# Performance work log

Measured on AMD Instinct MI355X. Metric: run time of the kernel, lower is better.

Reference implementation:

```python
import math
import jax
import jax.numpy as jnp
from jax import lax

D_MODEL = 1024
BATCH = 4
SEQ = 4096
DEPTH = 4
DEC_BATCH = 32
DEC_SEQ = 8
PAST_LEN = 8192
PAGE_SIZE = 128

N_A_LAYERS = DEPTH // 2
N_B_LAYERS = DEPTH - N_A_LAYERS
CONV_W = 3
D_FF = 2816
N_HEADS = 16
HEAD_DIM = D_MODEL // N_HEADS
N_KV = 4
HPG = N_HEADS // N_KV
ROPE_DIM = HEAD_DIM // 4
ROPE_THETA = 500000.0
L_CMP = 32
L_SEL = 64
N_SEL = 16
WINDOW = 512
CMP_HIDDEN = 4 * HEAD_DIM
Q_BLOCK = 64
N_KV_ENTRIES = 4
N_WIN_ENTRIES = 2
EPS = 1e-6
NEG = -1e30
TINY = 1e-30
FORCE_SCORE = 1e4
POS_PAD = -(1 << 30)


def rmsnorm(x, g):
    xf = x.astype(jnp.float32)
    y = xf * lax.rsqrt(jnp.mean(xf * xf, axis=-1, keepdims=True) + EPS)
    return (y * g.astype(jnp.float32)).astype(x.dtype)


def swiglu(x, w_in, w_out):
    g, u = jnp.split(x @ w_in, 2, axis=-1)
    return (jax.nn.silu(g) * u) @ w_out


def partial_rope(x, pos):
    half = ROPE_DIM // 2
    inv_freq = ROPE_THETA ** (-jnp.arange(half, dtype=jnp.float32) / half)
    ang = pos.astype(jnp.float32)[:, None] * inv_freq[None, :]
    cos = jnp.cos(ang)[:, None, :]
    sin = jnp.sin(ang)[:, None, :]
    xr = x[..., :ROPE_DIM].astype(jnp.float32)
    x1, x2 = xr[..., :half], xr[..., half:]
    rot = jnp.concatenate([x1 * cos - x2 * sin, x2 * cos + x1 * sin], axis=-1).astype(x.dtype)
    return jnp.concatenate([rot, x[..., ROPE_DIM:]], axis=-1)


def masked_softmax(s, mask):
    m = jnp.max(jnp.where(mask, s, NEG), axis=-1, keepdims=True)
    e = jnp.exp(jnp.where(mask, s - m, NEG))
    return e / jnp.maximum(jnp.sum(e, axis=-1, keepdims=True), TINY)


def short_conv(hn, prev, w_in, w_conv, w_out):
    t = hn.shape[1]
    b_gate, c_gate, xh = jnp.split(hn @ w_in, 3, axis=-1)
    u = c_gate * xh
    up = jnp.concatenate([prev.astype(u.dtype), u], axis=1)
    conv = w_conv[0] * up[:, 0:t]
    for j in range(1, CONV_W):
        conv = conv + w_conv[j] * up[:, j:j + t]
    return (b_gate * conv) @ w_out, up[:, t:]


def shared_kv_rows(h, pos, kv_norm, w_kv, k_norm):
    n, t, _ = h.shape
    p = (rmsnorm(h, kv_norm) @ w_kv).reshape(n, t, 6, N_KV, HEAD_DIM)
    k_sel = partial_rope(rmsnorm(p[:, :, 2], k_norm[1]), pos)
    k_win = partial_rope(rmsnorm(p[:, :, 4], k_norm[2]), pos)
    kv_rows = jnp.stack([p[:, :, 0], p[:, :, 1], k_sel, p[:, :, 3]], axis=2)
    win_rows = jnp.stack([k_win, p[:, :, 5]], axis=2)
    return kv_rows, win_rows


def compress_blocks(kv_full, k_norm_c, cmp_pe, cmp_w1, cmp_w2):
    n, t_pad = kv_full.shape[:2]
    nbc = t_pad // L_CMP
    rows = kv_full[:, :, :2].reshape(n, nbc, L_CMP, 2, N_KV, HEAD_DIM)
    rows = rows + jnp.swapaxes(cmp_pe, 0, 1)[:, :, None, :].astype(rows.dtype)
    hid = jax.nn.gelu(jnp.einsum('nclegd,eldf->ncegf', rows, cmp_w1))
    out = jnp.einsum('ncegf,efd->ncegd', hid, cmp_w2)
    return rmsnorm(out[:, :, 0], k_norm_c), out[:, :, 1]


def build_shared(h, pos, kv_past, win_prev, win_prev_pos, w):
    n, t, _ = h.shape
    kv_rows, win_rows = shared_kv_rows(h, pos, w['kv_norm'], w['w_kv'], w['k_norm'])
    total = kv_past.shape[1] + t
    t_pad = -(-total // L_SEL) * L_SEL
    kv_full = jnp.concatenate([kv_past.astype(kv_rows.dtype), kv_rows,
                               jnp.zeros((n, t_pad - total) + kv_rows.shape[2:], kv_rows.dtype)], axis=1)
    k_c, v_c = compress_blocks(kv_full, w['k_norm'][0], w['cmp_pe'], w['cmp_w1'], w['cmp_w2'])
    pad = WINDOW - win_prev.shape[1]
    win_all = jnp.concatenate([jnp.zeros((n, pad) + win_rows.shape[2:], win_rows.dtype),
                               win_prev.astype(win_rows.dtype), win_rows], axis=1)
    win_pos = jnp.concatenate([jnp.full((pad,), POS_PAD, jnp.int32), win_prev_pos, pos])
    new_win = win_all[:, win_all.shape[1] - min(WINDOW, total):]
    shared = (k_c, v_c, kv_full[:, :, 2], kv_full[:, :, 3], win_all[:, :, 0], win_all[:, :, 1], win_pos)
    return shared, kv_rows, new_win


def nsa_mixer(hn, q_pos, shared, w_qg, q_norm, w_o):
    k_c, v_c, k_sel, v_sel, win_k, win_v, win_pos = shared
    n, tq, _ = hn.shape
    hd = N_HEADS * HEAD_DIM
    qg = hn @ w_qg
    q = rmsnorm(qg[..., :hd].reshape(n, tq, N_HEADS, HEAD_DIM), q_norm)
    q_rot = partial_rope(q, q_pos)
    gates = jax.nn.sigmoid(qg[..., hd:].astype(jnp.float32)).reshape(n, tq, N_KV, HPG, 3)
    qb = math.gcd(Q_BLOCK, tq)
    nqb = tq // qb
    nbc = k_c.shape[1]
    nbs = k_sel.shape[1] // L_SEL
    n_sel = min(N_SEL, nbs)
    scale = HEAD_DIM ** -0.5

    def blockify(a):
        return jnp.swapaxes(a.reshape((n, nqb, qb) + a.shape[2:]), 0, 1)

    xs = (blockify(q.reshape(n, tq, N_KV, HPG, HEAD_DIM)), blockify(q_rot.reshape(n, tq, N_KV, HPG, HEAD_DIM)),
          blockify(gates), q_pos.reshape(nqb, qb), jnp.arange(nqb, dtype=jnp.int32) * qb)
    n_idx = jnp.arange(n)[:, None, None, None]
    g_idx = jnp.arange(N_KV)[None, None, :, None]
    cmp_end = (jnp.arange(nbc) + 1) * L_CMP - 1
    blk = jnp.arange(nbs)
    sel_off = jnp.arange(L_SEL)

    def block(args):
        qc, qr, gt, pos, j0 = args
        s = jnp.einsum('nqghd,ncgd->nqghc', qc, k_c).astype(jnp.float32) * scale
        vis = (cmp_end[None, :] <= pos[:, None])[None, :, None, None, :]
        p_c = masked_softmax(s, vis)
        o_c = jnp.einsum('nqghc,ncgd->nqghd', p_c.astype(v_c.dtype), v_c)
        imp = p_c.sum(axis=3).reshape(n, qb, N_KV, nbs, L_SEL // L_CMP).sum(-1)
        cur = (pos // L_SEL)[:, None]
        forced = ((blk == 0) | (blk == cur) | (blk == cur - 1))[None, :, None, :]
        valid = (blk * L_SEL <= pos[:, None])[None, :, None, :]
        score = jnp.where(valid, jnp.where(forced, FORCE_SCORE, imp), NEG)
        _, idx = lax.top_k(score, n_sel)
        tok = (idx[..., None] * L_SEL + sel_off).reshape(n, qb, N_KV, n_sel * L_SEL)
        ks = k_sel[n_idx, tok, g_idx]
        vs = v_sel[n_idx, tok, g_idx]
        s = jnp.einsum('nqghd,nqgsd->nqghs', qr, ks).astype(jnp.float32) * scale
        vis = (tok <= pos[None, :, None, None])[:, :, :, None, :]
        o_s = jnp.einsum('nqghs,nqgsd->nqghd', masked_softmax(s, vis).astype(vs.dtype), vs)
        kw = lax.dynamic_slice_in_dim(win_k, j0, WINDOW + qb, axis=1)
        vw = lax.dynamic_slice_in_dim(win_v, j0, WINDOW + qb, axis=1)
        pw = lax.dynamic_slice_in_dim(win_pos, j0, WINDOW + qb)
        d = pos[:, None] - pw[None, :]
        vis = ((d >= 0) & (d <= WINDOW))[None, :, None, None, :]
        s = jnp.einsum('nqghd,nkgd->nqghk', qr, kw).astype(jnp.float32) * scale
        o_w = jnp.einsum('nqghk,nkgd->nqghd', masked_softmax(s, vis).astype(vw.dtype), vw)
        o = gt[..., 0:1] * o_c.astype(jnp.float32) + gt[..., 1:2] * o_s.astype(jnp.float32) \
            + gt[..., 2:3] * o_w.astype(jnp.float32)
        return o.astype(qc.dtype)

    o = lax.map(block, xs)
    o = jnp.swapaxes(o, 0, 1).reshape(n, tq, hd)
    return o @ w_o


def trunk(x, pos, conv_prev, kv_past, win_prev, win_prev_pos, w):
    h = x
    conv_states = []
    shared = None
    kv_rows = None
    new_win = None
    for layer in range(DEPTH):
        h = h + 0.5 * swiglu(rmsnorm(h, w['ffn_a_norm'][layer]), w['ffn_a_w_in'][layer], w['ffn_a_w_out'][layer])
        hn = rmsnorm(h, w['mix_norm'][layer])
        if layer < N_A_LAYERS:
            y, st = short_conv(hn, conv_prev[layer], w['conv_w_in'][layer], w['conv_w'][layer], w['conv_w_out'][layer])
            conv_states.append(st)
        else:
            b = layer - N_A_LAYERS
            y = nsa_mixer(hn, pos, shared, w['nsa_w_qg'][b], w['nsa_q_norm'][b], w['nsa_w_o'][b])
        h = h + y
        h = h + 0.5 * swiglu(rmsnorm(h, w['ffn_b_norm'][layer]), w['ffn_b_w_in'][layer], w['ffn_b_w_out'][layer])
        if layer == N_A_LAYERS - 1:
            shared, kv_rows, new_win = build_shared(h, pos, kv_past, win_prev, win_prev_pos, w)
    return h, kv_rows, new_win, jnp.stack(conv_states)


def setup_inputs(seed: int = 0) -> dict:
    key = jax.random.key(seed)
    ks = jax.random.split(key, 32)
    f32 = jnp.float32

    def nrm(k, shape, scale):
        return jax.random.normal(k, shape, f32) * scale

    def gain(k, shape):
        return 1.0 + 0.01 * jax.random.normal(k, shape, f32)

    n_pages = PAST_LEN // PAGE_SIZE
    n_pool = (DEC_BATCH * n_pages * 5) // 4
    wb = min(WINDOW, PAST_LEN)
    hd = N_HEADS * HEAD_DIM
    page_table = jax.random.permutation(ks[5], n_pool)[:DEC_BATCH * n_pages].reshape(DEC_BATCH, n_pages).astype(jnp.int32)
    return {
        'x_prompt': nrm(ks[0], (BATCH, SEQ, D_MODEL), 1.0),
        'x_sample': nrm(ks[1], (DEC_BATCH, DEC_SEQ, D_MODEL), 1.0),
        'cache_kv': nrm(ks[2], (n_pool, PAGE_SIZE, N_KV_ENTRIES, N_KV, HEAD_DIM), 1.0),
        'cache_win': nrm(ks[3], (DEC_BATCH, wb, N_WIN_ENTRIES, N_KV, HEAD_DIM), 1.0),
        'state_conv': nrm(ks[4], (N_A_LAYERS, DEC_BATCH, CONV_W - 1, D_MODEL), 1.0),
        'page_table': page_table,
        'ffn_a_norm': gain(ks[6], (DEPTH, D_MODEL)),
        'ffn_a_w_in': nrm(ks[7], (DEPTH, D_MODEL, 2 * D_FF), D_MODEL ** -0.5),
        'ffn_a_w_out': nrm(ks[8], (DEPTH, D_FF, D_MODEL), D_FF ** -0.5),
        'mix_norm': gain(ks[9], (DEPTH, D_MODEL)),
        'ffn_b_norm': gain(ks[10], (DEPTH, D_MODEL)),
        'ffn_b_w_in': nrm(ks[11], (DEPTH, D_MODEL, 2 * D_FF), D_MODEL ** -0.5),
        'ffn_b_w_out': nrm(ks[12], (DEPTH, D_FF, D_MODEL), D_FF ** -0.5),
        'conv_w_in': nrm(ks[13], (N_A_LAYERS, D_MODEL, 3 * D_MODEL), D_MODEL ** -0.5),
        'conv_w': nrm(ks[14], (N_A_LAYERS, CONV_W, D_MODEL), CONV_W ** -0.5),
        'conv_w_out': nrm(ks[15], (N_A_LAYERS, D_MODEL, D_MODEL), D_MODEL ** -0.5),
        'kv_norm': gain(ks[16], (D_MODEL,)),
        'w_kv': nrm(ks[17], (D_MODEL, 6 * N_KV * HEAD_DIM), D_MODEL ** -0.5),
        'k_norm': gain(ks[18], (3, HEAD_DIM)),
        'cmp_pe': nrm(ks[19], (2, L_CMP, HEAD_DIM), 0.1),
        'cmp_w1': nrm(ks[20], (2, L_CMP, HEAD_DIM, CMP_HIDDEN), (L_CMP * HEAD_DIM) ** -0.5),
        'cmp_w2': nrm(ks[21], (2, CMP_HIDDEN, HEAD_DIM), CMP_HIDDEN ** -0.5),
        'nsa_w_qg': nrm(ks[22], (N_B_LAYERS, D_MODEL, hd + 3 * N_HEADS), D_MODEL ** -0.5),
        'nsa_q_norm': gain(ks[23], (N_B_LAYERS, HEAD_DIM)),
        'nsa_w_o': nrm(ks[24], (N_B_LAYERS, hd, D_MODEL), hd ** -0.5),
    }
# ... rest of the reference not shown
```

## Files before the change

### kernel.hip

```cpp
#ifdef CPU_TEST
#include "shim.h"
#else
#include <hip/hip_runtime.h>
#endif
#include <cstdint>
#include <cstddef>
#include <cmath>
#include <cstring>
typedef unsigned short bf16_t;
#ifndef CPU_TEST
#define HOSTDEV __host__ __device__
#else
#define HOSTDEV
#endif
HOSTDEV inline bf16_t f2bf(float f) { unsigned u; memcpy(&u, &f, 4); u = (u + 0x7fffu + ((u >> 16) & 1u)) >> 16; return (bf16_t)u; }
HOSTDEV inline float bf2f(bf16_t b) { unsigned u = (unsigned)b << 16; float f; memcpy(&f, &u, 4); return f; }

#ifdef CFG_SMALL
constexpr int D_MODEL = 256, BATCH = 1, SEQ = 2048, DEPTH = 4, DEC_BATCH = 2, DEC_SEQ = 8, PAST_LEN = 2048, PAGE_SIZE = 128, D_FF = 256, N_HEADS = 4, N_KV = 2;
#else
constexpr int D_MODEL = 1024, BATCH = 4, SEQ = 4096, DEPTH = 4, DEC_BATCH = 32, DEC_SEQ = 8, PAST_LEN = 8192, PAGE_SIZE = 128, D_FF = 2816, N_HEADS = 16, N_KV = 4;
#endif
constexpr int N_A = DEPTH / 2, N_B = DEPTH - N_A, HD = 64, HPG = N_HEADS / N_KV, L_CMP = 32, L_SEL = 64, N_SEL = 16, WINDOW = 512, CMP_HID = 4 * HD;
constexpr int MP = BATCH * SEQ, MS = DEC_BATCH * DEC_SEQ, MT = MP + MS, NSEQ = BATCH + DEC_BATCH;
// ... 870 lines not shown
                        const size_t o0 = (e & 1) ? vimg_off(kv, 8 * fq) : kimg_off(kv, 8 * fq), o1 = (e & 1) ? vimg_off(kv, 32 + 8 * fq) : kimg_off(kv, 32 + 8 * fq);
                        *(u32x4*)(img + o0) = pack8(rot0[0], rot0[1], 1.0f); *(u32x4*)(img + o1) = pack8(v[1][0], v[1][1], 1.0f);
                    } else {
                        const int c = ri.t / L_CMP, l = ri.t % L_CMP; const int r = (ri.seq * NBC_P + c) * N_KV + g;
                        bf16_t* ap = acp + ((size_t)e * RP_CMP + r) * (L_CMP * HD) + l * HD + 8 * fq; const float* pp = pe + ((size_t)e * L_CMP + l) * HD + 8 * fq;
                        *(u32x4*)(ap) = pack8(rot0[0] + *(const f32x4*)(pp), rot0[1] + *(const f32x4*)(pp + 4), 1.0f);
                        *(u32x4*)(ap + 32) = pack8(v[1][0] + *(const f32x4*)(pp + 32), v[1][1] + *(const f32x4*)(pp + 36), 1.0f);
                    }
                }
                asm volatile("" ::: "memory");
            }
    }
};
}

namespace pg8 {
struct EpiGelu {
    static constexpr bool PERM = true, AFTER_DRAIN = false;
    bf16_t* hid;
    __device__ __forceinline__ void operator()(const f32x4 (&acc)[2][2][4][2], const Unit& u, int wr, int wc, int fr, int fq) const {
        const int row0 = u.pm * BM + wr * 64 + fr;
#pragma unroll
        for (int ai = 0; ai < 2; ++ai)
#pragma unroll
            for (int m = 0; m < 4; ++m) {
                const int row = row0 + ai * HALF + m * 16;
#pragma unroll
                for (int bj = 0; bj < 2; ++bj) {
                    float a[8];
#pragma unroll
                    for (int n = 0; n < 2; ++n)
#pragma unroll
                        for (int i = 0; i < 4; ++i) { const float x = acc[ai][bj][m][n][i]; a[n * 4 + i] = x * __builtin_amdgcn_rcpf(1.0f + __expf(-1.5957691216057308f * (x + 0.044715f * x * x * x))); }
                    u32x4 w; w.x = cvt_pk_bf16(a[0], a[1]); w.y = cvt_pk_bf16(a[2], a[3]); w.z = cvt_pk_bf16(a[4], a[5]); w.w = cvt_pk_bf16(a[6], a[7]);
                    *(u32x4*)(hid + (size_t)row * CMP_HID + bj * HALF + wc * 32 + 8 * fq) = w;
                }
            }
    }
};
struct CmpOrder {
    int nunits, per_e, G, c;
    __device__ bool next(int i, Unit& u) const { const int L = i * G + c; if (L >= nunits) return false; u.pm = L; u.pn = L / per_e; return true; }
    __device__ __forceinline__ void a_ready(const Unit&) const {}
    __device__ __forceinline__ void done(const Unit&) const {}
};
}
constexpr int LDS_RING_C = 131072;
namespace att {
typedef short bf16x8 __attribute__((ext_vector_type(8)));
typedef short s16x4 __attribute__((ext_vector_type(4)));
typedef float f32x16 __attribute__((ext_vector_type(16)));
typedef __attribute__((address_space(3))) unsigned char* ldsp;
constexpr int TILE_B = 8192;
constexpr int L_KB = 0, L_VB = 2 * TILE_B, L_IMP = 4 * TILE_B, L_SELM = L_IMP + 64 * 64 * 4, L_END = L_SELM + 64 * 8;
constexpr float NEGB = -1e30f;
constexpr float QSCALE = 0.125f * 1.4426950408889634f;
__device__ __forceinline__ int crow(int r, int hi) { return (r & 3) + 8 * (r >> 2) + 4 * hi; }
__device__ __forceinline__ void glds16(const void* gsrc, unsigned lds_dst) { unsigned keep;
    asm volatile("s_mov_b32 %0, m0\n\ts_mov_b32 m0, %2\n\ts_nop 0\n\tglobal_load_lds_dwordx4 %1, off\n\ts_mov_b32 m0, %0" : "=&s"(keep) : "v"(gsrc), "s"(lds_dst) : "memory"); }
__device__ __forceinline__ unsigned cvtpk(float lo, float hi) { unsigned r; asm volatile("v_cvt_pk_bf16_f32 %0, %1, %2" : "=v"(r) : "v"(lo), "v"(hi)); return r; }
__device__ __forceinline__ float halfmax(float m) { auto rr = __builtin_amdgcn_permlane32_swap(__float_as_uint(m), __float_as_uint(m), false, false); return fmaxf(__uint_as_float(rr[0]), __uint_as_float(rr[1])); }
__device__ __forceinline__ float halfsum(float m) { auto rr = __builtin_amdgcn_permlane32_swap(__float_as_uint(m), __float_as_uint(m), false, false); return __uint_as_float(rr[0]) + __uint_as_float(rr[1]); }
__device__ __forceinline__ s16x4 vtr(ldsp p) { typedef short v4i16_t __attribute__((ext_vector_type(4))); return __builtin_bit_cast(s16x4, __builtin_amdgcn_ds_read_tr16_b64_v4i16((__attribute__((address_space(3))) v4i16_t*)p)); }
#define ATT_BAR_L() asm volatile("s_waitcnt lgkmcnt(0)\n\ts_barrier" ::: "memory")
#define ATT_WAIT_BAR(N) asm volatile("s_waitcnt vmcnt(" #N ") lgkmcnt(0)\n\ts_barrier" ::: "memory")
__device__ __forceinline__ void dma_tile(const unsigned char* img, unsigned lds_dst, int wid, int lane) { glds16(img + wid * 1024 + lane * 16, (unsigned)__builtin_amdgcn_readfirstlane(lds_dst + wid * 1024)); }
__device__ __forceinline__ void qk(f32x16& p0, f32x16& p1, ldsp kbuf, const bf16x8 (&qf)[4], float cinit, int r32, int hi) {
    f32x16 c;
#pragma unroll
    for (int r = 0; r < 16; ++r) c[r] = cinit;
    p0 = c; p1 = c;
#pragma unroll
    for (int s = 0; s < 4; ++s) {
        const bf16x8 k0 = *(const __attribute__((address_space(3))) bf16x8*)(kbuf + (2 * s + hi) * 1024 + r32 * 16);
        const bf16x8 k1 = *(const __attribute__((address_space(3))) bf16x8*)(kbuf + (2 * s + hi) * 1024 + r32 * 16 + 512);
        p0 = __builtin_amdgcn_mfma_f32_32x32x16_bf16(k0, qf[s], p0, 0, 0, 0);
        p1 = __builtin_amdgcn_mfma_f32_32x32x16_bf16(k1, qf[s], p1, 0, 0, 0);
    }
}
__device__ __forceinline__ void pv(f32x16 (&o)[2], ldsp vbuf, const f32x16& p0, const f32x16& p1, int lane, int hi) {
    unsigned pk[4][4];
#pragma unroll
    for (int k = 0; k < 4; ++k) { pk[0][k] = cvtpk(p0[2 * k], p0[2 * k + 1]); pk[1][k] = cvtpk(p0[8 + 2 * k], p0[9 + 2 * k]); pk[2][k] = cvtpk(p1[2 * k], p1[2 * k + 1]); pk[3][k] = cvtpk(p1[8 + 2 * k], p1[9 + 2 * k]); }
    const int vp0 = ((lane >> 4) & 1) * 32 + (lane & 3) * 8 + (4 * hi + ((lane & 15) >> 2)) * 64;
#pragma unroll
    for (int d0 = 0; d0 < 2; ++d0)
#pragma unroll
        for (int s = 0; s < 4; ++s) {
            const s16x4 lo = vtr(vbuf + d0 * 4096 + s * 1024 + vp0), hh = vtr(vbuf + d0 * 4096 + s * 1024 + 512 + vp0);
            const bf16x8 vf = (bf16x8){lo[0], lo[1], lo[2], lo[3], hh[0], hh[1], hh[2], hh[3]};
            typedef unsigned u32x4 __attribute__((ext_vector_type(4)));
            const u32x4 pw = (u32x4){pk[s][0], pk[s][1], pk[s][2], pk[s][3]};
            o[d0] = __builtin_amdgcn_mfma_f32_32x32x16_bf16(vf, __builtin_bit_cast(bf16x8, pw), o[d0], 0, 0, 0);
        }
}
struct Run { float m, l; f32x16 o[2]; };
template <bool EMASK> __device__ __forceinline__ void tile_step(Run& R, ldsp kbuf, ldsp vbuf, const bf16x8 (&qf)[4], float cinit, int lo_b_, int hi_b_, int lane, int r32, int hi) {
    int lo_b = lo_b_ - 4 * hi, hi_b = hi_b_ - 4 * hi;
    if (EMASK) asm volatile("" : "+v"(lo_b), "+v"(hi_b));
    f32x16 p0, p1; qk(p0, p1, kbuf, qf, cinit, r32, hi);
    if (EMASK) {
#pragma unroll
        for (int r = 0; r < 16; ++r) { const int kc_ = (r & 3) + 8 * (r >> 2); if (kc_ < lo_b || kc_ > hi_b) p0[r] = NEGB; if (kc_ + 32 < lo_b || kc_ + 32 > hi_b) p1[r] = NEGB; }
    }
    float rm = fmaxf(p0[0], p1[0]);
#pragma unroll
    for (int r = 1; r < 16; ++r) rm = fmaxf(rm, fmaxf(p0[r], p1[r]));
    rm = halfmax(rm);
    const float mn = fmaxf(R.m, rm), alpha = __builtin_amdgcn_exp2f(R.m - mn);
    R.m = mn; R.l *= alpha;
#pragma unroll
    for (int r = 0; r < 16; ++r) { R.o[0][r] *= alpha; R.o[1][r] *= alpha; }
    float ls = 0.f;
#pragma unroll
    for (int r = 0; r < 16; ++r) {
        float e0 = __builtin_amdgcn_exp2f(p0[r] - mn), e1 = __builtin_amdgcn_exp2f(p1[r] - mn);
        if (EMASK) { const int kc_ = (r & 3) + 8 * (r >> 2); if (kc_ < lo_b || kc_ > hi_b) e0 = 0.f; if (kc_ + 32 < lo_b || kc_ + 32 > hi_b) e1 = 0.f; }
        p0[r] = e0; p1[r] = e1; ls += e0 + e1;
    }
    R.l += ls;
    pv(R.o, vbuf, p0, p1, lane, hi);
}
struct Tensors {
    const bf16_t* qn; const bf16_t* qr;
    const unsigned char* ksel; const unsigned char* vsel; const unsigned char* kwin; const unsigned char* vwin;
    const unsigned char* kc; const unsigned char* vc;
    const float* gates; bf16_t* ob;
};
template <bool SEL> __device__ __forceinline__ void branch(Run& R, const unsigned char* kimg, const unsigned char* vimg, int t0, int t1, int jdiag, unsigned long long selm, int iq,
                                                           const bf16x8 (&qf)[4], unsigned lds0, ldsp lds, int wid, int lane, int r32, int hi) {
    R.m = NEGB; R.l = 0.f;
#pragma unroll
    for (int r = 0; r < 16; ++r) { R.o[0][r] = 0.f; R.o[1][r] = 0.f; }
    dma_tile(kimg + (size_t)t0 * TILE_B, lds0 + L_KB, wid, lane); dma_tile(vimg + (size_t)t0 * TILE_B, lds0 + L_VB, wid, lane);
    for (int t = t0; t <= t1; ++t) {
        const int b = (t - t0) & 1;
        if (t < t1) { dma_tile(kimg + (size_t)(t + 1) * TILE_B, lds0 + L_KB + (b ^ 1) * TILE_B, wid, lane); dma_tile(vimg + (size_t)(t + 1) * TILE_B, lds0 + L_VB + (b ^ 1) * TILE_B, wid, lane); ATT_WAIT_BAR(2); }
        else ATT_WAIT_BAR(0);
        const float cinit = (!SEL || ((selm >> t) & 1ull)) ? 0.f : NEGB;
        const bool lowm = !SEL && (t == jdiag - 8);
        if (t == jdiag || lowm) tile_step<true>(R, lds + L_KB + b * TILE_B, lds + L_VB + b * TILE_B, qf, cinit, lowm ? iq : 0, (t == jdiag) ? iq : 63, lane, r32, hi);
        else tile_step<false>(R, lds + L_KB + b * TILE_B, lds + L_VB + b * TILE_B, qf, cinit, 0, 63, lane, r32, hi);
        ATT_BAR_L();
    }
}
__device__ __forceinline__ void load_q(bf16x8 (&qf)[4], const bf16_t* qrow, int hi) {
#pragma unroll
    for (int s = 0; s < 4; ++s) qf[s] = *(const bf16x8*)(qrow + 16 * s + 8 * hi);
}
__device__ __forceinline__ void unit(const Tensors& T, int n, int j, int g, ldsp lds, unsigned lds0, int wid, int lane) {
    const int r32 = lane & 31, hi = lane >> 5, ql = r32 >> 2, hq = r32 & 3, iq = 8 * wid + ql;
    const int row = n * SEQ + 64 * j + iq, head = g * HPG + hq, pos = 64 * j + iq;
    const size_t img_ng = ((size_t)n * N_KV + g);
    f32x16 oacc[2];
#pragma unroll
    for (int r = 0; r < 16; ++r) { oacc[0][r] = 0.f; oacc[1][r] = 0.f; }
    const float* gt = T.gates + (size_t)row * 3 * N_HEADS + head * 3;
    const float g_c = gt[0], g_s = gt[1], g_w = gt[2];
    bf16x8 qf[4];
    unsigned long long selm;
    {
        load_q(qf, T.qn + (size_t)row * HDM + head * HD, hi);
        const int ntc = (2 * j + 2 + 63) / 64;
        const unsigned char* kci = T.kc + img_ng * (NBC_P / 64) * TILE_B; const unsigned char* vci = T.vc + img_ng * (NBC_P / 64) * TILE_B;
        dma_tile(kci, lds0 + L_KB, wid, lane); dma_tile(vci, lds0 + L_VB, wid, lane);
        if (ntc > 1) { dma_tile(kci + TILE_B, lds0 + L_KB + TILE_B, wid, lane); dma_tile(vci + TILE_B, lds0 + L_VB + TILE_B, wid, lane); }
        ATT_WAIT_BAR(0);
        int cmax = ((pos + 1) >> 5) - 1 - 4 * hi;
        asm volatile("" : "+v"(cmax));
        f32x16 s0, s1, s2, s3;
        qk(s0, s1, lds + L_KB, qf, 0.f, r32, hi);
        if (ntc > 1) qk(s2, s3, lds + L_KB + TILE_B, qf, 0.f, r32, hi);
        else {
#pragma unroll
            for (int r = 0; r < 16; ++r) { s2[r] = NEGB; s3[r] = NEGB; }
        }
        float mx = NEGB;
#pragma unroll
        for (int r = 0; r < 16; ++r) { const int kv = (r & 3) + 8 * (r >> 2);
            if (kv > cmax) s0[r] = NEGB; if (kv + 32 > cmax) s1[r] = NEGB; if (kv + 64 > cmax) s2[r] = NEGB; if (kv + 96 > cmax) s3[r] = NEGB;
            mx = fmaxf(fmaxf(mx, fmaxf(s0[r], s1[r])), fmaxf(s2[r], s3[r])); }
        mx = halfmax(mx);
        float ls = 0.f;
#pragma unroll
        for (int r = 0; r < 16; ++r) { const int kv = (r & 3) + 8 * (r >> 2);
            s0[r] = (kv > cmax) ? 0.f : __builtin_amdgcn_exp2f(s0[r] - mx); s1[r] = (kv + 32 > cmax) ? 0.f : __builtin_amdgcn_exp2f(s1[r] - mx);
            s2[r] = (kv + 64 > cmax) ? 0.f : __builtin_amdgcn_exp2f(s2[r] - mx); s3[r] = (kv + 96 > cmax) ? 0.f : __builtin_amdgcn_exp2f(s3[r] - mx);
            ls += (s0[r] + s1[r]) + (s2[r] + s3[r]); }
        ls = halfsum(ls);
        const float inv = 1.0f / fmaxf(ls, 1e-30f);
#pragma unroll
        for (int r = 0; r < 16; ++r) { s0[r] *= inv; s1[r] *= inv; s2[r] *= inv; s3[r] *= inv; }
        __attribute__((address_space(3))) float* imp = (__attribute__((address_space(3))) float*)(lds + L_IMP) + iq * 64;
#pragma unroll
        for (int r = 0; r < 16; r += 2) { const int bl = crow(r, hi) >> 1;
            float v0 = s0[r] + s0[r + 1], v1 = s1[r] + s1[r + 1], v2 = s2[r] + s2[r + 1], v3 = s3[r] + s3[r + 1];
            v0 += __shfl_xor(v0, 1); v0 += __shfl_xor(v0, 2); v1 += __shfl_xor(v1, 1); v1 += __shfl_xor(v1, 2);
            v2 += __shfl_xor(v2, 1); v2 += __shfl_xor(v2, 2); v3 += __shfl_xor(v3, 1); v3 += __shfl_xor(v3, 2);
            if (hq == 0) { imp[bl] = v0; imp[16 + bl] = v1; imp[32 + bl] = v2; imp[48 + bl] = v3; } }
        Run Rc;
#pragma unroll
        for (int r = 0; r < 16; ++r) { Rc.o[0][r] = 0.f; Rc.o[1][r] = 0.f; }
        pv(Rc.o, lds + L_VB, s0, s1, lane, hi);
        if (ntc > 1) pv(Rc.o, lds + L_VB + TILE_B, s2, s3, lane, hi);
#pragma unroll
        for (int r = 0; r < 16; ++r) { oacc[0][r] += g_c * Rc.o[0][r]; oacc[1][r] += g_c * Rc.o[1][r]; }
        asm volatile("s_waitcnt lgkmcnt(0)" ::: "memory");
        __attribute__((address_space(3))) unsigned long long* selw = (__attribute__((address_space(3))) unsigned long long*)(lds + L_SELM);
        for (int qq = 0; qq < 8; ++qq) {
            const float v = ((__attribute__((address_space(3))) float*)(lds + L_IMP))[(8 * wid + qq) * 64 + lane];
            const bool valid = lane <= j, forced = (lane == 0) || (lane == j) || (lane == j - 1);
            const unsigned key = valid ? (forced ? 0x7f000000u : __float_as_uint(v) + 1u) : 0u;
            unsigned long long m;
            if (j + 1 <= N_SEL) m = __ballot(valid);
            else {
                unsigned Tt = 0u;
                for (int bit = 30; bit >= 0; --bit) { const unsigned cand = Tt | (1u << bit); if (__popcll(__ballot(key >= cand)) >= N_SEL) Tt = cand; }
                const unsigned long long gtm = __ballot(key > Tt), eqm = __ballot(key == Tt);
                const int need = N_SEL - __popcll(gtm);
                const bool pick = (key == Tt) && (__popcll(eqm & ((1ull << lane) - 1ull)) < need);
                m = gtm | __ballot(pick);
            }
            if (lane == 0) selw[8 * wid + qq] = m;
        }
        asm volatile("s_waitcnt lgkmcnt(0)" ::: "memory");
// ... 43 lines not shown
    const int c = lane & 7;
#pragma unroll 1
    for (int ib = 0; ib < 8; ib += 4)
#pragma unroll
    for (int it = ib; it < ib + 4; ++it) {
        const int row = 8 * it + (lane >> 3);
        f32x4_t k0 = {0.f, 0.f, 0.f, 0.f}, k1 = k0, v0 = k0, v1 = k0;
        if (row < nrows) { const float* kp = ksrc + (size_t)row * stride + 8 * c; const float* vp = vsrc + (size_t)row * stride + 8 * c;
            k0 = *(const f32x4_t*)kp; k1 = *(const f32x4_t*)(kp + 4); v0 = *(const f32x4_t*)vp; v1 = *(const f32x4_t*)(vp + 4); }
        u32x4 kw, vw; kw.x = cvtpk(k0[0], k0[1]); kw.y = cvtpk(k0[2], k0[3]); kw.z = cvtpk(k1[0], k1[1]); kw.w = cvtpk(k1[2], k1[3]);
        vw.x = cvtpk(v0[0], v0[1]); vw.y = cvtpk(v0[2], v0[3]); vw.z = cvtpk(v1[0], v1[1]); vw.w = cvtpk(v1[2], v1[3]);
        *(__attribute__((address_space(3))) u32x4*)(kimg + c * 1024 + row * 16) = kw;
        *(__attribute__((address_space(3))) u32x4*)(vimg + (c >> 2) * 4096 + (row >> 3) * 512 + (row & 7) * 64 + (c & 3) * 16) = vw;
    }
    asm volatile("s_waitcnt lgkmcnt(0)" ::: "memory");
}
#define ATT_BAR_ALL() asm volatile("s_waitcnt vmcnt(0) lgkmcnt(0)\n\ts_barrier" ::: "memory")
__device__ __forceinline__ float merge_stats(ldsp lds, float m_own, float l_own_half, int wid, int r32, int hi) {
    __attribute__((address_space(3))) float* xm = (__attribute__((address_space(3))) float*)(lds + S_XM); __attribute__((address_space(3))) float* xl = (__attribute__((address_space(3))) float*)(lds + S_XL);
    const float l_own = halfsum(l_own_half);
    if (hi == 0) { xm[wid * 32 + r32] = m_own; xl[wid * 32 + r32] = l_own; }
    ATT_BAR_ALL();
    float M = NEGB;
#pragma unroll
    for (int w = 0; w < 8; ++w) M = fmaxf(M, xm[w * 32 + r32]);
    float L = 0.f;
#pragma unroll
    for (int w = 0; w < 8; ++w) L += __builtin_amdgcn_exp2f(xm[w * 32 + r32] - M) * xl[w * 32 + r32];
    const float wgt = __builtin_amdgcn_exp2f(m_own - M) / fmaxf(L, 1e-30f);
    ATT_BAR_ALL();
    return wgt;
}
__device__ __forceinline__ void sample_unit(const STensors& T, int b, int g, ldsp lds, int wid, int lane) {
    const int r32 = lane & 31, hi = lane >> 5, ql = r32 >> 2, hq = r32 & 3;
    const int row = MP + b * DEC_SEQ + ql, head = g * HPG + hq, seq = BATCH + b;
    ldsp kimg = lds + wid * S_STAGE, vimg = kimg + TILE_B;
    f32x16 oacc[2];
#pragma unroll
    for (int r = 0; r < 16; ++r) { oacc[0][r] = 0.f; oacc[1][r] = 0.f; }
    const float* gt = T.gates + (size_t)row * 3 * N_HEADS + head * 3;
    const float g_c = gt[0], g_s = gt[1], g_w = gt[2];
    bf16x8 qf[4];
    __attribute__((address_space(3))) float* xm = (__attribute__((address_space(3))) float*)(lds + S_XM); __attribute__((address_space(3))) float* xl = (__attribute__((address_space(3))) float*)(lds + S_XL);
    __attribute__((address_space(3))) float* imp = (__attribute__((address_space(3))) float*)(lds + S_IMP);
    __attribute__((address_space(3))) unsigned long long* selw = (__attribute__((address_space(3))) unsigned long long*)(lds + S_SELM);
    {
        load_q(qf, T.qn + (size_t)row * HDM + head * HD, hi);
        constexpr int NTC = NBC_PAST / 64;
        f32x16 p0, p1; const bool mine = wid < NTC;
        float rm = NEGB;
        if (mine) {
            const float* kcp = T.kc + (((size_t)seq * NBC_MAX + 64 * wid) * N_KV + g) * HD; const float* vcp = T.vc + (((size_t)seq * NBC_MAX + 64 * wid) * N_KV + g) * HD;
            stage_kv(kimg, vimg, kcp, vcp, N_KV * HD, 64, lane);
            qk(p0, p1, kimg, qf, 0.f, r32, hi);
#pragma unroll
            for (int r = 0; r < 16; ++r) rm = fmaxf(rm, fmaxf(p0[r], p1[r]));
            rm = halfmax(rm);
        }
        if (hi == 0) xm[wid * 32 + r32] = rm;
        ATT_BAR_ALL();
        float M = NEGB;
#pragma unroll
        for (int w = 0; w < 8; ++w) M = fmaxf(M, xm[w * 32 + r32]);
        float ls = 0.f;
        if (mine) {
#pragma unroll
            for (int r = 0; r < 16; ++r) { p0[r] = __builtin_amdgcn_exp2f(p0[r] - M); p1[r] = __builtin_amdgcn_exp2f(p1[r] - M); ls += p0[r] + p1[r]; }
            ls = halfsum(ls);
        }
        if (hi == 0) xl[wid * 32 + r32] = ls;
        ATT_BAR_ALL();
        float L = 0.f;
#pragma unroll
        for (int w = 0; w < 8; ++w) L += xl[w * 32 + r32];
        const float inv = 1.0f / fmaxf(L, 1e-30f);
        if (mine) {
#pragma unroll
            for (int r = 0; r < 16; ++r) { p0[r] *= inv; p1[r] *= inv; }
#pragma unroll
            for (int r = 0; r < 16; r += 2) { const int bl = crow(r, hi) >> 1;
                float v0 = p0[r] + p0[r + 1], v1 = p1[r] + p1[r + 1];
                v0 += __shfl_xor(v0, 1); v0 += __shfl_xor(v0, 2); v1 += __shfl_xor(v1, 1); v1 += __shfl_xor(v1, 2);
                if (hq == 0) { imp[ql * 128 + 32 * wid + bl] = v0; imp[ql * 128 + 32 * wid + 16 + bl] = v1; } }
            Run Rc;
#pragma unroll
            for (int r = 0; r < 16; ++r) { Rc.o[0][r] = 0.f; Rc.o[1][r] = 0.f; }
            pv(Rc.o, vimg, p0, p1, lane, hi);
#pragma unroll
            for (int r = 0; r < 16; ++r) { oacc[0][r] += g_c * Rc.o[0][r]; oacc[1][r] += g_c * Rc.o[1][r]; }
        }
        ATT_BAR_ALL();
    }
    {
        constexpr int NCAND = NBS_S - 1;
        const float v0 = imp[wid * 128 + lane], v1 = imp[wid * 128 + 64 + lane];
        const unsigned key0 = (lane == 0) ? 0x7f000000u : __float_as_uint(v0) + 1u;
        const unsigned key1 = (lane + 64 == NCAND - 1) ? 0x7f000000u : __float_as_uint(v1) + 1u;
        unsigned Tt = 0u;
        for (int bit = 30; bit >= 0; --bit) { const unsigned cand = Tt | (1u << bit); if (__popcll(__ballot(key0 >= cand)) + __popcll(__ballot(key1 >= cand)) >= N_SEL - 1) Tt = cand; }
        const unsigned long long gt0 = __ballot(key0 > Tt), gt1 = __ballot(key1 > Tt), eq0 = __ballot(key0 == Tt), eq1 = __ballot(key1 == Tt);
        const int need = (N_SEL - 1) - __popcll(gt0) - __popcll(gt1);
        const unsigned long long below = (1ull << lane) - 1ull;
        const bool pick0 = (key0 == Tt) && (__popcll(eq0 & below) < need);
        const bool pick1 = (key1 == Tt) && (__popcll(eq0) + __popcll(eq1 & below) < need);
        const unsigned long long m0 = gt0 | __ballot(pick0), m1 = gt1 | __ballot(pick1);
        if (lane == 0) { selw[wid * 2] = m0; selw[wid * 2 + 1] = m1; }
        ATT_BAR_ALL();
    }
    load_q(qf, T.qr + (size_t)row * HDM + head * HD, hi);
    {
        unsigned long long U0 = 0ull, U1 = 0ull;
#pragma unroll
        for (int q = 0; q < 8; ++q) { U0 |= selw[q * 2]; U1 |= selw[q * 2 + 1]; }
        U0 = __builtin_amdgcn_readfirstlane((unsigned)U0) | ((unsigned long long)__builtin_amdgcn_readfirstlane((unsigned)(U0 >> 32)) << 32);
        U1 = __builtin_amdgcn_readfirstlane((unsigned)U1) | ((unsigned long long)__builtin_amdgcn_readfirstlane((unsigned)(U1 >> 32)) << 32);
        const unsigned long long my0 = selw[ql * 2], my1 = selw[ql * 2 + 1];
        Run R; R.m = NEGB; R.l = 0.f;
#pragma unroll
        for (int r = 0; r < 16; ++r) { R.o[0][r] = 0.f; R.o[1][r] = 0.f; }
        int idx = 0;
        for (int half = 0; half < 2; ++half) {
            unsigned long long U = half ? U1 : U0;
            while (U) {
                const int bit = __builtin_ctzll(U); U &= U - 1ull;
                if ((idx++ & 7) != wid) continue;
                const int blk = 64 * half + bit;
                const int page = T.page_table[b * N_PAGES + (blk * L_SEL) / PAGE_SIZE];
                const float* base = T.cache_kv + (((size_t)page * PAGE_SIZE + (blk * L_SEL) % PAGE_SIZE) * 4) * N_KV * HD + g * HD;
                stage_kv(kimg, vimg, base + 2 * N_KV * HD, base + 3 * N_KV * HD, 4 * N_KV * HD, 64, lane);
                const bool selected = ((half ? my1 : my0) >> bit) & 1ull;
                tile_step<false>(R, kimg, vimg, qf, selected ? 0.f : NEGB, 0, 63, lane, r32, hi);
            }
        }
        if ((idx & 7) == wid) {
            const float* base = T.out + O_KVS + (((size_t)b * DEC_SEQ) * 4) * N_KV * HD + g * HD;
            stage_kv(kimg, vimg, base + 2 * N_KV * HD, base + 3 * N_KV * HD, 4 * N_KV * HD, DEC_SEQ, lane);
            tile_step<true>(R, kimg, vimg, qf, 0.f, 0, ql, lane, r32, hi);
        }
        const float wgt = merge_stats(lds, R.m, R.l, wid, r32, hi) * g_s;
#pragma unroll
        for (int r = 0; r < 16; ++r) { oacc[0][r] += wgt * R.o[0][r]; oacc[1][r] += wgt * R.o[1][r]; }
    }
    {
        Run R; R.m = NEGB; R.l = 0.f;
#pragma unroll
        for (int r = 0; r < 16; ++r) { R.o[0][r] = 0.f; R.o[1][r] = 0.f; }
        for (int t = wid; t < WINDOW / 64; t += 8) {
            const float* base = T.cache_win + (((size_t)b * WINDOW + 64 * t) * 2) * N_KV * HD + g * HD;
            stage_kv(kimg, vimg, base, base + N_KV * HD, 2 * N_KV * HD, 64, lane);
            if (t == 0) tile_step<true>(R, kimg, vimg, qf, 0.f, ql, 63, lane, r32, hi); else tile_step<false>(R, kimg, vimg, qf, 0.f, 0, 63, lane, r32, hi);
        }
        if (wid == 0) {
            const float* base = T.winrows + (((size_t)(MP + b * DEC_SEQ)) * 2) * N_KV * HD + g * HD;
            stage_kv(kimg, vimg, base, base + N_KV * HD, 2 * N_KV * HD, DEC_SEQ, lane);
            tile_step<true>(R, kimg, vimg, qf, 0.f, 0, ql, lane, r32, hi);
        }
        const float wgt = merge_stats(lds, R.m, R.l, wid, r32, hi) * g_w;
#pragma unroll
        for (int r = 0; r < 16; ++r) { oacc[0][r] += wgt * R.o[0][r]; oacc[1][r] += wgt * R.o[1][r]; }
    }
    {
        __attribute__((address_space(3))) float* mine = (__attribute__((address_space(3))) float*)(lds + wid * S_STAGE);
#pragma unroll
        for (int d0 = 0; d0 < 2; ++d0)
#pragma unroll
            for (int rr = 0; rr < 4; ++rr) *(__attribute__((address_space(3))) f32x4_t*)(mine + r32 * 64 + 32 * d0 + 8 * rr + 4 * hi) = (f32x4_t){oacc[d0][4 * rr], oacc[d0][4 * rr + 1], oacc[d0][4 * rr + 2], oacc[d0][4 * rr + 3]};
        ATT_BAR_ALL();
        const int tid = wid * 64 + lane, orow = tid >> 4, oc4 = (tid & 15) * 4;
        f32x4_t s = {0.f, 0.f, 0.f, 0.f};
#pragma unroll
        for (int w = 0; w < 8; ++w) s += *(const __attribute__((address_space(3))) f32x4_t*)((__attribute__((address_space(3))) float*)(lds + w * S_STAGE) + orow * 64 + oc4);
        typedef unsigned u32x2 __attribute__((ext_vector_type(2)));
        u32x2 wv; wv.x = cvtpk(s[0], s[1]); wv.y = cvtpk(s[2], s[3]);
        const int oq = orow >> 2, oh = orow & 3;
        *(u32x2*)(T.ob + (size_t)(MP + b * DEC_SEQ + oq) * HDM + (g * HPG + oh) * HD + oc4) = wv;
        ATT_BAR_ALL();
    }
}
__device__ __forceinline__ void sample_phase(const STensors& T, ldsp lds, int wid, int lane, int cu, int ncu) {
    for (int c = cu; c < DEC_BATCH * N_KV; c += ncu) sample_unit(T, c / N_KV, c % N_KV, lds, wid, lane);
}
}


namespace att {
__device__ __forceinline__ void cmp_out_wave(int task, const bf16_t* hid, int R, int nbc, int seq0, const bf16_t* w2t, const float* k_norm0, float* kc, float* vc, unsigned char* kci, unsigned char* vci, int lane) {
    const int r32 = lane & 31, hi = lane >> 5;
    const int r0 = task * 32, e = r0 >= R ? 1 : 0, r = r0 - e * R + r32;
    const bf16_t* hrow = hid + ((size_t)e * R + r) * CMP_HID; const bf16_t* wrow = w2t + ((size_t)e * HD + r32) * CMP_HID;
    f32x16 o0, o1;
#pragma unroll
    for (int k = 0; k < 16; ++k) { o0[k] = 0.f; o1[k] = 0.f; }
#pragma unroll 4
    for (int s_ = 0; s_ < CMP_HID / 16; ++s_) {
        const bf16x8 hb_ = *(const bf16x8*)(hrow + 16 * s_ + 8 * hi);
        const bf16x8 w0 = *(const bf16x8*)(wrow + 16 * s_ + 8 * hi), w1 = *(const bf16x8*)(wrow + (size_t)32 * CMP_HID + 16 * s_ + 8 * hi);
        o0 = __builtin_amdgcn_mfma_f32_32x32x16_bf16(w0, hb_, o0, 0, 0, 0); o1 = __builtin_amdgcn_mfma_f32_32x32x16_bf16(w1, hb_, o1, 0, 0, 0);
    }
    if (e == 0) {
        float ss = 0.f;
#pragma unroll
        for (int k = 0; k < 16; ++k) ss += o0[k] * o0[k] + o1[k] * o1[k];
        ss = halfsum(ss);
        const float rn = rsqrtf(ss * (1.0f / HD) + EPS);
#pragma unroll
        for (int k = 0; k < 16; ++k) { o0[k] *= rn * k_norm0[crow(k, hi)]; o1[k] *= rn * k_norm0[32 + crow(k, hi)]; }
    }
    const int g = r % N_KV, c = (r / N_KV) % nbc, sq = r / (N_KV * nbc);
    float* dst = (e == 0 ? kc : vc) + (((size_t)(seq0 + sq) * NBC_MAX + c) * N_KV + g) * HD;
#pragma unroll
    for (int rr = 0; rr < 4; ++rr) { *(f32x4_t*)(dst + 8 * rr + 4 * hi) = (f32x4_t){o0[4 * rr], o0[4 * rr + 1], o0[4 * rr + 2], o0[4 * rr + 3]};
                                      *(f32x4_t*)(dst + 32 + 8 * rr + 4 * hi) = (f32x4_t){o1[4 * rr], o1[4 * rr + 1], o1[4 * rr + 2], o1[4 * rr + 3]}; }
    if (kci) {
        unsigned char* img = (e == 0 ? kci : vci) + (((size_t)sq * N_KV + g) * (NBC_P / 64) + c / 64) * 8192; const int kv = c % 64;
        typedef unsigned u32x2 __attribute__((ext_vector_type(2)));
#pragma unroll
        for (int rr = 0; rr < 4; ++rr) {
            u32x2 a; a.x = cvtpk(o0[4 * rr], o0[4 * rr + 1]); a.y = cvtpk(o0[4 * rr + 2], o0[4 * rr + 3]);
            u32x2 bq; bq.x = cvtpk(o1[4 * rr], o1[4 * rr + 1]); bq.y = cvtpk(o1[4 * rr + 2], o1[4 * rr + 3]);
            const int d0 = 8 * rr, d1 = 32 + 8 * rr;
            *(u32x2*)(img + (e == 0 ? kimg_off(kv, d0) : vimg_off(kv, d0)) + 8 * hi) = a;
// ... 369 lines not shown
```

Baseline: 4.952 ms.

## Triple-buffer attention K/V tiles and skip online-softmax rescale below threshold

The prompt attention branch loop moves from double to triple-buffered LDS tiles, so tile t+2 is prefetched and the per-iteration trailing barrier goes away. The softmax step now rescales the running output only when some row max grows by more than a threshold (lazy rescale), and unselected rows are handled by a row_on flag instead of seeding the accumulator with a large negative value. Per-element mask zeroing after exp is dropped, and the DMA uses a scalar base plus vector offset. This cuts barrier stalls, exp/multiply work and address VGPRs, but uses more LDS (which may lower occupancy) and depends on masked scores underflowing to zero in exp.

```diff
diff --git a/kernel.hip b/kernel.hip
--- a/kernel.hip
+++ b/kernel.hip
@@ -946,7 +946,7 @@
 typedef float f32x16 __attribute__((ext_vector_type(16)));
 typedef __attribute__((address_space(3))) unsigned char* ldsp;
 constexpr int TILE_B = 8192;
-constexpr int L_KB = 0, L_VB = 2 * TILE_B, L_IMP = 4 * TILE_B, L_SELM = L_IMP + 64 * 64 * 4, L_END = L_SELM + 64 * 8;
+constexpr int L_KB = 0, L_VB = 3 * TILE_B, L_IMP = 6 * TILE_B, L_SELM = L_IMP + 64 * 64 * 4, L_END = L_SELM + 64 * 8;
 constexpr float NEGB = -1e30f;
 constexpr float QSCALE = 0.125f * 1.4426950408889634f;
 __device__ __forceinline__ int crow(int r, int hi) { return (r & 3) + 8 * (r >> 2) + 4 * hi; }
@@ -958,18 +958,16 @@
 __device__ __forceinline__ s16x4 vtr(ldsp p) { typedef short v4i16_t __attribute__((ext_vector_type(4))); return __builtin_bit_cast(s16x4, __builtin_amdgcn_ds_read_tr16_b64_v4i16((__attribute__((address_space(3))) v4i16_t*)p)); }
 #define ATT_BAR_L() asm volatile("s_waitcnt lgkmcnt(0)\n\ts_barrier" ::: "memory")
 #define ATT_WAIT_BAR(N) asm volatile("s_waitcnt vmcnt(" #N ") lgkmcnt(0)\n\ts_barrier" ::: "memory")
-__device__ __forceinline__ void dma_tile(const unsigned char* img, unsigned lds_dst, int wid, int lane) { glds16(img + wid * 1024 + lane * 16, (unsigned)__builtin_amdgcn_readfirstlane(lds_dst + wid * 1024)); }
-__device__ __forceinline__ void qk(f32x16& p0, f32x16& p1, ldsp kbuf, const bf16x8 (&qf)[4], float cinit, int r32, int hi) {
-    f32x16 c;
-#pragma unroll
-    for (int r = 0; r < 16; ++r) c[r] = cinit;
-    p0 = c; p1 = c;
+__device__ __forceinline__ void dma_tile(const unsigned char* img, unsigned lds_dst, int wid, int lane) { unsigned keep; const unsigned voff = (unsigned)(wid * 1024 + lane * 16);
+    asm volatile("s_mov_b32 %0, m0\n\ts_mov_b32 m0, %3\n\ts_nop 0\n\tglobal_load_lds_dwordx4 %1, %2\n\ts_mov_b32 m0, %0" : "=&s"(keep) : "v"(voff), "s"(img), "s"((unsigned)__builtin_amdgcn_readfirstlane(lds_dst + wid * 1024)) : "memory"); }
+__device__ __forceinline__ void qk(f32x16& p0, f32x16& p1, ldsp kbuf, const bf16x8 (&qf)[4], int r32, int hi) {
+    const f32x16 z = {0.f, 0.f, 0.f, 0.f, 0.f, 0.f, 0.f, 0.f, 0.f, 0.f, 0.f, 0.f, 0.f, 0.f, 0.f, 0.f};
 #pragma unroll
     for (int s = 0; s < 4; ++s) {
         const bf16x8 k0 = *(const __attribute__((address_space(3))) bf16x8*)(kbuf + (2 * s + hi) * 1024 + r32 * 16);
         const bf16x8 k1 = *(const __attribute__((address_space(3))) bf16x8*)(kbuf + (2 * s + hi) * 1024 + r32 * 16 + 512);
-        p0 = __builtin_amdgcn_mfma_f32_32x32x16_bf16(k0, qf[s], p0, 0, 0, 0);
-        p1 = __builtin_amdgcn_mfma_f32_32x32x16_bf16(k1, qf[s], p1, 0, 0, 0);
+        p0 = __builtin_amdgcn_mfma_f32_32x32x16_bf16(k0, qf[s], s == 0 ? z : p0, 0, 0, 0);
+        p1 = __builtin_amdgcn_mfma_f32_32x32x16_bf16(k1, qf[s], s == 0 ? z : p1, 0, 0, 0);
     }
 }
 __device__ __forceinline__ void pv(f32x16 (&o)[2], ldsp vbuf, const f32x16& p0, const f32x16& p1, int lane, int hi) {
@@ -989,10 +987,11 @@
         }
 }
 struct Run { float m, l; f32x16 o[2]; };
-template <bool EMASK> __device__ __forceinline__ void tile_step(Run& R, ldsp kbuf, ldsp vbuf, const bf16x8 (&qf)[4], float cinit, int lo_b_, int hi_b_, int lane, int r32, int hi) {
+constexpr float RESC_THR = 6.0f;
+template <bool EMASK> __device__ __forceinline__ void tile_step(Run& R, ldsp kbuf, ldsp vbuf, const bf16x8 (&qf)[4], bool row_on, int lo_b_, int hi_b_, int lane, int r32, int hi) {
     int lo_b = lo_b_ - 4 * hi, hi_b = hi_b_ - 4 * hi;
     if (EMASK) asm volatile("" : "+v"(lo_b), "+v"(hi_b));
-    f32x16 p0, p1; qk(p0, p1, kbuf, qf, cinit, r32, hi);
+    f32x16 p0, p1; qk(p0, p1, kbuf, qf, r32, hi);
     if (EMASK) {
 #pragma unroll
         for (int r = 0; r < 16; ++r) { const int kc_ = (r & 3) + 8 * (r >> 2); if (kc_ < lo_b || kc_ > hi_b) p0[r] = NEGB; if (kc_ + 32 < lo_b || kc_ + 32 > hi_b) p1[r] = NEGB; }
@@ -1000,18 +999,17 @@
     float rm = fmaxf(p0[0], p1[0]);
 #pragma unroll
     for (int r = 1; r < 16; ++r) rm = fmaxf(rm, fmaxf(p0[r], p1[r]));
-    rm = halfmax(rm);
-    const float mn = fmaxf(R.m, rm), alpha = __builtin_amdgcn_exp2f(R.m - mn);
-    R.m = mn; R.l *= alpha;
-#pragma unroll
-    for (int r = 0; r < 16; ++r) { R.o[0][r] *= alpha; R.o[1][r] *= alpha; }
+    rm = row_on ? halfmax(rm) : NEGB;
+    if (__any(rm - R.m > RESC_THR)) {
+        const float mn = fmaxf(R.m, rm), alpha = __builtin_amdgcn_exp2f(R.m - mn);
+        R.m = mn; R.l *= alpha;
+#pragma unroll
+        for (int r = 0; r < 16; ++r) { R.o[0][r] *= alpha; R.o[1][r] *= alpha; }
+    }
+    const float meff = row_on ? R.m : 1e30f;
     float ls = 0.f;
 #pragma unroll
-    for (int r = 0; r < 16; ++r) {
-        float e0 = __builtin_amdgcn_exp2f(p0[r] - mn), e1 = __builtin_amdgcn_exp2f(p1[r] - mn);
-        if (EMASK) { const int kc_ = (r & 3) + 8 * (r >> 2); if (kc_ < lo_b || kc_ > hi_b) e0 = 0.f; if (kc_ + 32 < lo_b || kc_ + 32 > hi_b) e1 = 0.f; }
-        p0[r] = e0; p1[r] = e1; ls += e0 + e1;
-    }
+    for (int r = 0; r < 16; ++r) { const float e0 = __builtin_amdgcn_exp2f(p0[r] - meff), e1 = __builtin_amdgcn_exp2f(p1[r] - meff); p0[r] = e0; p1[r] = e1; ls += e0 + e1; }
     R.l += ls;
     pv(R.o, vbuf, p0, p1, lane, hi);
 }
@@ -1027,16 +1025,18 @@
 #pragma unroll
     for (int r = 0; r < 16; ++r) { R.o[0][r] = 0.f; R.o[1][r] = 0.f; }
     dma_tile(kimg + (size_t)t0 * TILE_B, lds0 + L_KB, wid, lane); dma_tile(vimg + (size_t)t0 * TILE_B, lds0 + L_VB, wid, lane);
+    if (t0 < t1) { dma_tile(kimg + (size_t)(t0 + 1) * TILE_B, lds0 + L_KB + TILE_B, wid, lane); dma_tile(vimg + (size_t)(t0 + 1) * TILE_B, lds0 + L_VB + TILE_B, wid, lane); }
+    int b = 0;
     for (int t = t0; t <= t1; ++t) {
-        const int b = (t - t0) & 1;
-        if (t < t1) { dma_tile(kimg + (size_t)(t + 1) * TILE_B, lds0 + L_KB + (b ^ 1) * TILE_B, wid, lane); dma_tile(vimg + (size_t)(t + 1) * TILE_B, lds0 + L_VB + (b ^ 1) * TILE_B, wid, lane); ATT_WAIT_BAR(2); }
-        else ATT_WAIT_BAR(0);
-        const float cinit = (!SEL || ((selm >> t) & 1ull)) ? 0.f : NEGB;
+        if (t < t1) ATT_WAIT_BAR(2); else ATT_WAIT_BAR(0);
+        if (t + 2 <= t1) { const int b2 = (b >= 1) ? b - 1 : 2; dma_tile(kimg + (size_t)(t + 2) * TILE_B, lds0 + L_KB + b2 * TILE_B, wid, lane); dma_tile(vimg + (size_t)(t + 2) * TILE_B, lds0 + L_VB + b2 * TILE_B, wid, lane); }
+        const bool row_on = !SEL || ((selm >> t) & 1ull);
         const bool lowm = !SEL && (t == jdiag - 8);
-        if (t == jdiag || lowm) tile_step<true>(R, lds + L_KB + b * TILE_B, lds + L_VB + b * TILE_B, qf, cinit, lowm ? iq : 0, (t == jdiag) ? iq : 63, lane, r32, hi);
-        else tile_step<false>(R, lds + L_KB + b * TILE_B, lds + L_VB + b * TILE_B, qf, cinit, 0, 63, lane, r32, hi);
-        ATT_BAR_L();
-    }
+        if (t == jdiag || lowm) tile_step<true>(R, lds + L_KB + b * TILE_B, lds + L_VB + b * TILE_B, qf, row_on, lowm ? iq : 0, (t == jdiag) ? iq : 63, lane, r32, hi);
+        else tile_step<false>(R, lds + L_KB + b * TILE_B, lds + L_VB + b * TILE_B, qf, row_on, 0, 63, lane, r32, hi);
+        b = (b == 2) ? 0 : b + 1;
+    }
+    ATT_BAR_L();
 }
 __device__ __forceinline__ void load_q(bf16x8 (&qf)[4], const bf16_t* qrow, int hi) {
 #pragma unroll
@@ -1063,8 +1063,8 @@
         int cmax = ((pos + 1) >> 5) - 1 - 4 * hi;
         asm volatile("" : "+v"(cmax));
         f32x16 s0, s1, s2, s3;
-        qk(s0, s1, lds + L_KB, qf, 0.f, r32, hi);
-        if (ntc > 1) qk(s2, s3, lds + L_KB + TILE_B, qf, 0.f, r32, hi);
+        qk(s0, s1, lds + L_KB, qf, r32, hi);
+        if (ntc > 1) qk(s2, s3, lds + L_KB + TILE_B, qf, r32, hi);
         else {
 #pragma unroll
             for (int r = 0; r < 16; ++r) { s2[r] = NEGB; s3[r] = NEGB; }
@@ -1214,7 +1214,7 @@
         if (mine) {
             const float* kcp = T.kc + (((size_t)seq * NBC_MAX + 64 * wid) * N_KV + g) * HD; const float* vcp = T.vc + (((size_t)seq * NBC_MAX + 64 * wid) * N_KV + g) * HD;
             stage_kv(kimg, vimg, kcp, vcp, N_KV * HD, 64, lane);
-            qk(p0, p1, kimg, qf, 0.f, r32, hi);
+            qk(p0, p1, kimg, qf, r32, hi);
 #pragma unroll
             for (int r = 0; r < 16; ++r) rm = fmaxf(rm, fmaxf(p0[r], p1[r]));
             rm = halfmax(rm);
@@ -1291,13 +1291,13 @@
                 const float* base = T.cache_kv + (((size_t)page * PAGE_SIZE + (blk * L_SEL) % PAGE_SIZE) * 4) * N_KV * HD + g * HD;
                 stage_kv(kimg, vimg, base + 2 * N_KV * HD, base + 3 * N_KV * HD, 4 * N_KV * HD, 64, lane);
                 const bool selected = ((half ? my1 : my0) >> bit) & 1ull;
-                tile_step<false>(R, kimg, vimg, qf, selected ? 0.f : NEGB, 0, 63, lane, r32, hi);
+                tile_step<false>(R, kimg, vimg, qf, selected, 0, 63, lane, r32, hi);
             }
         }
         if ((idx & 7) == wid) {
             const float* base = T.out + O_KVS + (((size_t)b * DEC_SEQ) * 4) * N_KV * HD + g * HD;
             stage_kv(kimg, vimg, base + 2 * N_KV * HD, base + 3 * N_KV * HD, 4 * N_KV * HD, DEC_SEQ, lane);
-            tile_step<true>(R, kimg, vimg, qf, 0.f, 0, ql, lane, r32, hi);
+            tile_step<true>(R, kimg, vimg, qf, true, 0, ql, lane, r32, hi);
         }
         const float wgt = merge_stats(lds, R.m, R.l, wid, r32, hi) * g_s;
 #pragma unroll
@@ -1310,25 +1310,26 @@
         for (int t = wid; t < WINDOW / 64; t += 8) {
             const float* base = T.cache_win + (((size_t)b * WINDOW + 64 * t) * 2) * N_KV * HD + g * HD;
             stage_kv(kimg, vimg, base, base + N_KV * HD, 2 * N_KV * HD, 64, lane);
-            if (t == 0) tile_step<true>(R, kimg, vimg, qf, 0.f, ql, 63, lane, r32, hi); else tile_step<false>(R, kimg, vimg, qf, 0.f, 0, 63, lane, r32, hi);
+            if (t == 0) tile_step<true>(R, kimg, vimg, qf, true, ql, 63, lane, r32, hi); else tile_step<false>(R, kimg, vimg, qf, true, 0, 63, lane, r32, hi);
         }
         if (wid == 0) {
             const float* base = T.winrows + (((size_t)(MP + b * DEC_SEQ)) * 2) * N_KV * HD + g * HD;
             stage_kv(kimg, vimg, base, base + N_KV * HD, 2 * N_KV * HD, DEC_SEQ, lane);
-            tile_step<true>(R, kimg, vimg, qf, 0.f, 0, ql, lane, r32, hi);
+            tile_step<true>(R, kimg, vimg, qf, true, 0, ql, lane, r32, hi);
         }
         const float wgt = merge_stats(lds, R.m, R.l, wid, r32, hi) * g_w;
 #pragma unroll
         for (int r = 0; r < 16; ++r) { oacc[0][r] += wgt * R.o[0][r]; oacc[1][r] += wgt * R.o[1][r]; }
     }
     {
+        const int lane2 = (int)lane_id_v(), r32 = lane2 & 31, hi = lane2 >> 5;
         __attribute__((address_space(3))) float* mine = (__attribute__((address_space(3))) float*)(lds + wid * S_STAGE);
 #pragma unroll
         for (int d0 = 0; d0 < 2; ++d0)
 #pragma unroll
             for (int rr = 0; rr < 4; ++rr) *(__attribute__((address_space(3))) f32x4_t*)(mine + r32 * 64 + 32 * d0 + 8 * rr + 4 * hi) = (f32x4_t){oacc[d0][4 * rr], oacc[d0][4 * rr + 1], oacc[d0][4 * rr + 2], oacc[d0][4 * rr + 3]};
         ATT_BAR_ALL();
-        const int tid = wid * 64 + lane, orow = tid >> 4, oc4 = (tid & 15) * 4;
+        const int tid = wid * 64 + (int)lane_id_v(), orow = tid >> 4, oc4 = (tid & 15) * 4;
         f32x4_t s = {0.f, 0.f, 0.f, 0.f};
 #pragma unroll
         for (int w = 0; w < 8; ++w) s += *(const __attribute__((address_space(3))) f32x4_t*)((__attribute__((address_space(3))) float*)(lds + w * S_STAGE) + orow * 64 + oc4);
```

Result: no change. 4.936 ms (-0.3%).
